# Kernel optimization log

Hardware: AMD Instinct MI355X
Metric: run time of the kernel (lower is better)

## Reference

```python
"""Hybrid parallel-branch decoder layer (Griffin-style gated merge of three token mixers).

Inputs:
  x         (BATCH, SEQ, D_MODEL)  residual stream
  mem       (BATCH, MEM_LEN, D_MODEL) fixed memory tokens
  positions (BATCH, SEQ) int32 absolute positions used by rotary embeddings
  per-layer parameters stacked along a leading DEPTH axis
Output:
  (BATCH, SEQ, D_MODEL)

Per layer: h = RMSNorm(x); one combined input projection of h is partitioned into
  branch A: DSA sparse attention (lightweight ReLU indexer -> top-k key gather) + SiLU gate path
  branch B: multi-head latent attention (low-rank q / kv, decoupled rotary key) + SiLU gate path
  branch M: 4-head cross-attention into the memory tokens + SiLU gate path
  three per-channel sigmoid merge gates (one per branch)
Each branch output * silu(gate path) is projected to D_MODEL, the branches are merged by
their sigmoid gates, and one output projection returns to the residual stream.
"""
import jax, jax.numpy as jnp
from jax import lax
import numpy as np

D_MODEL = 1024
BATCH = 8
SEQ = 2048
DEPTH = 1

MEM_LEN = 256
ROPE_THETA = 500000.0
EPS = 1e-6
NEG = -1e30
Q_BLOCK = 128
N_BRANCH = 3
BRANCH_WIDTH = 512
A_HEADS = 8
A_HEAD_DIM = 64
A_ROT = A_HEAD_DIM // 4
IDX_HEADS = 8
IDX_DIM = 64
TOPK_MAX = 256
B_HEADS = 8
B_NOPE = 64
B_ROPE = 32
B_VDIM = 64
B_QK = B_NOPE + B_ROPE
B_Q_RANK = 384
B_KV_RANK = 256
M_HEADS = 4
M_HEAD_DIM = 128

SPLITS = (
    A_HEADS * A_HEAD_DIM,
    A_HEADS * A_HEAD_DIM,
    A_HEADS * A_HEAD_DIM,
    IDX_HEADS * IDX_DIM,
    IDX_DIM,
    IDX_HEADS,
    BRANCH_WIDTH,
    B_Q_RANK,
    B_KV_RANK,
    B_ROPE,
    BRANCH_WIDTH,
    M_HEADS * M_HEAD_DIM,
    BRANCH_WIDTH,
    N_BRANCH * D_MODEL,
)
D_IN = (4 * A_HEADS * A_HEAD_DIM + IDX_DIM + IDX_HEADS + BRANCH_WIDTH
        + B_Q_RANK + B_KV_RANK + B_ROPE + BRANCH_WIDTH
        + M_HEADS * M_HEAD_DIM + BRANCH_WIDTH + N_BRANCH * D_MODEL)


def rms_norm(x, g):
    xf = x.astype(jnp.float32)
    y = xf * lax.rsqrt(jnp.mean(xf * xf, axis=-1, keepdims=True) + EPS)
    return (y * g.astype(jnp.float32)).astype(x.dtype)


def rope_tables(positions, rot_dim):
    inv_freq = ROPE_THETA ** (-(jnp.arange(0, rot_dim, 2, dtype=jnp.float32) / rot_dim))
    ang = positions.astype(jnp.float32)[..., None] * inv_freq
    return jnp.cos(ang), jnp.sin(ang)


def rotate(x, cos, sin):
    half = x.shape[-1] // 2
    x1 = x[..., :half].astype(jnp.float32)
    x2 = x[..., half:].astype(jnp.float32)
    return jnp.concatenate([x1 * cos - x2 * sin, x2 * cos + x1 * sin], axis=-1).astype(x.dtype)


def partial_rope(x, cos, sin):
    rd = 2 * cos.shape[-1]
    return jnp.concatenate([rotate(x[..., :rd], cos, sin), x[..., rd:]], axis=-1)


def to_blocks(t, nb):
    b = t.shape[0]
    return jnp.moveaxis(t.reshape((b, nb, Q_BLOCK) + t.shape[2:]), 1, 0)


def from_blocks(t):
    t = jnp.moveaxis(t, 0, 1)
    return t.reshape((t.shape[0], t.shape[1] * t.shape[2]) + t.shape[3:])


def dsa_attention(q, k, v, qi, ki, wi):
    """q,k,v (B,S,H,D); qi (B,S,HI,DI); ki (B,S,DI); wi (B,S,HI). Causal top-k sparse attention."""
    b, s, h, d = q.shape
    nb = s // Q_BLOCK
    topk = min(TOPK_MAX, s // 4)
    key_pos = jnp.arange(s)
    ki_f = ki.astype(jnp.float32)
    scale = d ** -0.5

    def one_block(args):
        qb, qib, wib, start = args
        q_pos = start + jnp.arange(Q_BLOCK)
        causal = key_pos[None, :] <= q_pos[:, None]
        dots = jnp.einsum('bqhc,bsc->bhqs', qib.astype(jnp.float32), ki_f) * (IDX_DIM ** -0.5)
        index = jnp.einsum('bhqs,bqh->bqs', jax.nn.relu(dots),
                           wib.astype(jnp.float32) * (IDX_HEADS ** -0.5))
        index = jnp.where(causal[None], index, NEG)
        _, idx = lax.top_k(index, topk)
        valid = idx <= q_pos[None, :, None]
        k_sel = jax.vmap(lambda kb, ib: kb[ib])(k, idx)
        v_sel = jax.vmap(lambda vb, ib: vb[ib])(v, idx)
        sc = jnp.einsum('bqhd,bqkhd->bhqk', qb, k_sel).astype(jnp.float32) * scale
        sc = jnp.where(valid[:, None], sc, NEG)
        p = jax.nn.softmax(sc, axis=-1).astype(v.dtype)
        return jnp.einsum('bhqk,bqkhd->bqhd', p, v_sel)

    starts = jnp.arange(nb) * Q_BLOCK
    out = lax.map(one_block, (to_blocks(q, nb), to_blocks(qi, nb), to_blocks(wi, nb), starts))
    return from_blocks(out)


def causal_attention(q, k, v):
    """Dense causal attention swept over 128-query blocks. q,k (B,S,H,Dq); v (B,S,H,Dv)."""
    b, s, h, dq = q.shape
    nb = s // Q_BLOCK
    key_pos = jnp.arange(s)
    scale = dq ** -0.5

    def one_block(args):
        qb, start = args
        q_pos = start + jnp.arange(Q_BLOCK)
        sc = jnp.einsum('bqhd,bkhd->bhqk', qb, k).astype(jnp.float32) * scale
        sc = jnp.where((key_pos[None, :] <= q_pos[:, None])[None, None], sc, NEG)
        p = jax.nn.softmax(sc, axis=-1).astype(v.dtype)
        return jnp.einsum('bhqk,bkhd->bqhd', p, v)

    starts = jnp.arange(nb) * Q_BLOCK
    return from_blocks(lax.map(one_block, (to_blocks(q, nb), starts)))


def setup_inputs(seed: int = 0) -> dict:
    key = jax.random.key(seed)
    ks = jax.random.split(key, 24)
    f32 = jnp.float32

    def w(k, shape, fan_in):
        return jax.random.normal(k, shape, f32) * (fan_in ** -0.5)

    def gain(k, shape):
        return 1.0 + 0.02 * jax.random.normal(k, shape, f32)

    x = jax.random.normal(ks[0], (BATCH, SEQ, D_MODEL), f32)
    mem = jax.random.normal(ks[1], (BATCH, MEM_LEN, D_MODEL), f32)
    offsets = jax.random.randint(ks[2], (BATCH, 1), 0, 4096, dtype=jnp.int32)
    positions = offsets + jnp.arange(SEQ, dtype=jnp.int32)[None, :]
    return {
        "x": x,
        "mem": mem,
        "positions": positions,
        "g_norm": gain(ks[3], (DEPTH, D_MODEL)),
        "w_in": w(ks[4], (DEPTH, D_MODEL, D_IN), D_MODEL),
        "g_qn_a": gain(ks[5], (DEPTH, A_HEAD_DIM)),
        "g_kn_a": gain(ks[6], (DEPTH, A_HEAD_DIM)),
        "g_cq": gain(ks[7], (DEPTH, B_Q_RANK)),
        "g_ckv": gain(ks[8], (DEPTH, B_KV_RANK)),
        "w_uq": w(ks[9], (DEPTH, B_Q_RANK, B_HEADS * B_QK), B_Q_RANK),
        "w_ukv": w(ks[10], (DEPTH, B_KV_RANK, B_HEADS * (B_NOPE + B_VDIM)), B_KV_RANK),
        "g_qn_b": gain(ks[11], (DEPTH, B_QK)),
        "g_kn_b": gain(ks[12], (DEPTH, B_QK)),
        "g_mem": gain(ks[13], (DEPTH, D_MODEL)),
        "w_mem_kv": w(ks[14], (DEPTH, D_MODEL, 2 * M_HEADS * M_HEAD_DIM), D_MODEL),
        "g_qn_m": gain(ks[15], (DEPTH, M_HEAD_DIM)),
        "g_kn_m": gain(ks[16], (DEPTH, M_HEAD_DIM)),
        "w_branch": w(ks[17], (DEPTH, N_BRANCH, BRANCH_WIDTH, D_MODEL), BRANCH_WIDTH),
        "w_out": w(ks[18], (DEPTH, D_MODEL, D_MODEL), D_MODEL),
    }


def reference(x, mem, positions, g_norm, w_in, g_qn_a, g_kn_a, g_cq, g_ckv, w_uq, w_ukv,
              g_qn_b, g_kn_b, g_mem, w_mem_kv, g_qn_m, g_kn_m, w_branch, w_out):
    b, s, _ = x.shape
    m_len = mem.shape[1]
    cos_a, sin_a = rope_tables(positions, A_ROT)
    cos_b, sin_b = rope_tables(positions, B_ROPE)
    split_at = [int(o) for o in np.cumsum(SPLITS)[:-1]]

    for layer in range(DEPTH):
        h = rms_norm(x, g_norm[layer])
        proj = h @ w_in[layer]
        (q_a, k_a, v_a, q_i, k_i, w_i, z_a, c_q, c_kv, k_rope, z_b, q_m, z_m,
         gate_logits) = jnp.split(proj, split_at, axis=-1)

        q_a = partial_rope(rms_norm(q_a.reshape(b, s, A_HEADS, A_HEAD_DIM), g_qn_a[layer]),
                           cos_a[:, :, None], sin_a[:, :, None])
        k_a = partial_rope(rms_norm(k_a.reshape(b, s, A_HEADS, A_HEAD_DIM), g_kn_a[layer]),
                           cos_a[:, :, None], sin_a[:, :, None])
        v_a = v_a.reshape(b, s, A_HEADS, A_HEAD_DIM)
        q_i = partial_rope(q_i.reshape(b, s, IDX_HEADS, IDX_DIM), cos_a[:, :, None], sin_a[:, :, None])
        k_i = partial_rope(k_i, cos_a, sin_a)
        o_a = dsa_attention(q_a, k_a, v_a, q_i, k_i, w_i)

        q_b = (rms_norm(c_q, g_cq[layer]) @ w_uq[layer]).reshape(b, s, B_HEADS, B_QK)
        kv_b = (rms_norm(c_kv, g_ckv[layer]) @ w_ukv[layer]).reshape(b, s, B_HEADS, B_NOPE + B_VDIM)
        k_nope, v_b = kv_b[..., :B_NOPE], kv_b[..., B_NOPE:]
        k_b = jnp.concatenate(
            [k_nope, jnp.broadcast_to(k_rope[:, :, None, :], (b, s, B_HEADS, B_ROPE))], axis=-1)
        q_b = rms_norm(q_b, g_qn_b[layer])
        k_b = rms_norm(k_b, g_kn_b[layer])
        q_b = jnp.concatenate(
            [q_b[..., :B_NOPE], rotate(q_b[..., B_NOPE:], cos_b[:, :, None], sin_b[:, :, None])], axis=-1)
        k_b = jnp.concatenate(
            [k_b[..., :B_NOPE], rotate(k_b[..., B_NOPE:], cos_b[:, :, None], sin_b[:, :, None])], axis=-1)
        o_b = causal_attention(q_b, k_b, v_b)

        kv_m = (rms_norm(mem, g_mem[layer]) @ w_mem_kv[layer]).reshape(b, m_len, 2, M_HEADS, M_HEAD_DIM)
        k_m = rms_norm(kv_m[:, :, 0], g_kn_m[layer])
        v_m = kv_m[:, :, 1]
        q_m = rms_norm(q_m.reshape(b, s, M_HEADS, M_HEAD_DIM), g_qn_m[layer])
        sc_m = jnp.einsum('bqhd,bmhd->bhqm', q_m, k_m).astype(jnp.float32) * (M_HEAD_DIM ** -0.5)
        p_m = jax.nn.softmax(sc_m, axis=-1).astype(v_m.dtype)
        o_m = jnp.einsum('bhqm,bmhd->bqhd', p_m, v_m)

        ys = jnp.stack([
            o_a.reshape(b, s, BRANCH_WIDTH) * jax.nn.silu(z_a),
            o_b.reshape(b, s, BRANCH_WIDTH) * jax.nn.silu(z_b),
            o_m.reshape(b, s, BRANCH_WIDTH) * jax.nn.silu(z_m),
        ], axis=0)
        branch = jnp.einsum('nbsw,nwd->nbsd', ys, w_branch[layer])
        gates = jax.nn.sigmoid(
            gate_logits.reshape(b, s, N_BRANCH, D_MODEL).astype(jnp.float32)).astype(x.dtype)
        merged = jnp.einsum('bsnd,nbsd->bsd', gates, branch)
        x = x + merged @ w_out[layer]
    return x
```

## Files before the change

kernel.hip:

```cpp
#include <hip/hip_runtime.h>
#include <cstdio>
#include <cstdint>
namespace pg8 {
#define PG8_LAS __attribute__((address_space(3)))
typedef unsigned short bf16_t;
typedef short bf16x8 __attribute__((ext_vector_type(8)));
typedef float f32x4 __attribute__((ext_vector_type(4)));
typedef unsigned u32x4 __attribute__((ext_vector_type(4)));
constexpr int BM = 256, BK = 64, HALF = 128, HTB = HALF * BK * 2  , STAGE_BYTES = 8 * HTB, NXCD = 8, WGM = 8;

__host__ __device__ __forceinline__ int lds_byte(int r, int c) { const int st = (r >> 4) * 2 + (c >> 5), rr = r & 15, cc = c & 31, ob = rr * 64 + cc * 2; return st * 1024 + (ob ^ (((ob >> 9) & 1) << 5)); }
__host__ __device__ __forceinline__ void stage_rc(int b, int& R, int& C) { const int st = b / 1024, sb = b % 1024, swz = sb ^ (((sb >> 9) & 1) << 5); R = (st >> 1) * 16 + swz / 64; C = (st & 1) * 32 + (swz % 64) / 2; }
__host__ __device__ __forceinline__ int perm32(int rho) { const int n = rho >> 4, i = rho & 15; return 8 * (i >> 2) + 4 * n + (i & 3); }

struct Unit { int pm, pn; };
struct Gemm { const bf16_t* A; const bf16_t* Bt; int M, N, K, lda; };

struct StaticOrder {
    int nM, nN, nwg, G, c;
    __host__ __device__ void init(int M, int N, int G_, int c_) { nM = M / BM; nN = N / BM; nwg = nM * nN; G = G_; c = c_; }
    __host__ __device__ bool next(int i, Unit& u) const {
        const long L = (long)i * G + c; if (L >= nwg) return false;
        int wgid = (int)L; { const int q = nwg / NXCD, r = nwg % NXCD, xcd = wgid % NXCD, off = wgid / NXCD; wgid = (xcd < r ? xcd * (q + 1) : r * (q + 1) + (xcd - r) * q) + off; }
        const int nig = WGM * nN, gid = wgid / nig, fm = gid * WGM, gsz = (nM - fm) < WGM ? (nM - fm) : WGM;
// ... 468 lines not shown
        for (int r = 0; r < 32; ++r) { const float v = srow[r]; u[r] = ((valid >> r) & 1u) ? ord_key(v) : 0u; }
#pragma unroll
        for (int si = 0; si < 5; ++si) { const int sft = 16 >> si;
            const unsigned msk = si == 0 ? 0x0000ffffu : (si == 1 ? 0x00ff00ffu : (si == 2 ? 0x0f0f0f0fu : (si == 3 ? 0x33333333u : 0x55555555u)));
#pragma unroll
            for (int k = 0; k < 32; ++k) if (!(k & sft)) { const unsigned tt = ((u[k] >> sft) ^ u[k + sft]) & msk; u[k + sft] ^= tt; u[k] ^= tt << sft; } }
        unsigned alive = valid, sel = 0u; int need = 256;
#pragma unroll
        for (int j = 31; j >= 0; --j) {
            const unsigned ones = alive & u[j];
            const unsigned cl = (unsigned)__popc(ones);
            int c = 0;
#pragma unroll
            for (int bt = 0; bt < 6; ++bt) c += __popcll(__ballot((cl >> bt) & 1u)) << bt;
            if (c >= need) { alive = ones; if (c == need) { sel |= ones; need = 0; break; } }
            else { need -= c; sel |= ones; alive &= ~u[j]; }
        }
        if (need > 0) {
            const int cnt = __popc(alive); int inc = cnt;
#pragma unroll
            for (int d = 1; d < 64; d <<= 1) { const int o = __shfl_up(inc, d); if (lane >= d) inc += o; }
            int k = need - (inc - cnt); k = k < 0 ? 0 : (k > cnt ? cnt : k);
            unsigned m = alive;
            for (int i = 0; i < k; ++i) { const unsigned low = m & (0u - m); sel |= low; m ^= low; }
        }
        mrow[lane] = sel;
    }
    __syncthreads();
}

__device__ __forceinline__ int crow(int r, int hi) { return (r & 3) + 8 * (r >> 2) + 4 * hi; }
template <int DQK, int DV, int MODE, int STRIP = 0>
__device__ __forceinline__ void attn_unit(LAS unsigned char* lds, const bf16* Qb, int qpitch, const bf16* Kb, int kpitch, const bf16* VTb, int skv,
                                          const unsigned* maskb, const bf16* Zb, bf16* Ob, int q0) {
    constexpr int TK = 128, KP = DQK + 8, VP = TK + 8;
    LAS bf16* Ks = (LAS bf16*)lds; LAS bf16* Vs = Ks + TK * KP;
    constexpr int CPR = DQK / 8;
    constexpr int NCK = TK * CPR, NCV = DV * (TK / 8);
    constexpr int RK = (NCK + 511) / 512, RV = (NCV + 511) / 512;
    constexpr int NKS = DQK / 16, NMT = DV / 32;
    int tid_ = threadIdx.x; asm volatile("" : "+v"(tid_));
    const int tid = tid_, lane = tid & 63, w = __builtin_amdgcn_readfirstlane(tid >> 6), r = lane & 31, hh = lane >> 5;
    const int NT = MODE == 0 ? skv / TK : (q0 + 256) / TK;
    const int qlo = q0 + 32 * w;
    bf16x8 qf[NKS];
    { const bf16* qrow = Qb + (size_t)(qlo + r) * qpitch + 8 * hh;
#pragma unroll
      for (int ks = 0; ks < NKS; ++ks) qf[ks] = *(const bf16x8*)(qrow + 16 * ks); }
    f32x16 o[NMT];
#pragma unroll
    for (int mt = 0; mt < NMT; ++mt)
#pragma unroll
        for (int i = 0; i < 16; ++i) o[mt][i] = 0.f;
    float m_run = NEGF, l_run = 0.f;
    v4u kreg[RK], vreg[RV];
#define ATT_PREFETCH(tile_) do { \
        _Pragma("unroll") for (int i_ = 0; i_ < RK; ++i_) { const int c_ = tid + 512 * i_; if (c_ < NCK) { const int row_ = c_ / CPR, cc_ = c_ % CPR; kreg[i_] = *(const v4u*)(Kb + (size_t)(TK * (tile_) + row_) * kpitch + 8 * cc_); } } \
        _Pragma("unroll") for (int i_ = 0; i_ < RV; ++i_) { const int c_ = tid + 512 * i_; if (c_ < NCV) { const int d_ = c_ >> 4, cc_ = c_ & 15; vreg[i_] = *(const v4u*)(VTb + (size_t)d_ * skv + TK * (tile_) + 8 * cc_); } } } while (0)
    if (STRIP != 2) ATT_PREFETCH(0);
    for (int tile = 0; tile < NT; ++tile) {
        __syncthreads();
        if (STRIP != 2) {
#pragma unroll
        for (int i = 0; i < RK; ++i) { const int c = tid + 512 * i; if (c < NCK) { const int row = c / CPR, cc = c % CPR; *(LAS v4u*)(Ks + row * KP + 8 * cc) = kreg[i]; } }
#pragma unroll
        for (int i = 0; i < RV; ++i) { const int c = tid + 512 * i; if (c < NCV) { const int d = c >> 4, cc = c & 15; *(LAS v4u*)(Vs + d * VP + 8 * cc) = vreg[i]; } }
        }
        __syncthreads();
        if (STRIP != 2 && tile + 1 < NT) ATT_PREFETCH(tile + 1);
        __builtin_amdgcn_sched_barrier(0);
        if (STRIP == 1) continue;
#pragma unroll 1
        for (int sub = 0; sub < 2; ++sub) {
        const int t64 = 2 * tile + sub;
        if (MODE != 0 && 64 * t64 > qlo + 31) continue;
        const LAS bf16* Kc = Ks + 64 * sub * KP; const LAS bf16* Vc = Vs + 64 * sub;
        unsigned mw0 = 0u, mw1 = 0u;
        if (MODE == 2) { const v2u mm = *(const v2u*)(maskb + (size_t)(qlo + r) * 64 + 2 * t64); mw0 = mm.x >> (4 * hh); mw1 = mm.y >> (4 * hh); }
        f32x16 s0, s1;
#pragma unroll
        for (int i = 0; i < 16; ++i) { s0[i] = 0.f; s1[i] = 0.f; }
#pragma unroll
        for (int ks = 0; ks < NKS; ++ks) {
            const bf16x8 a0 = *(const LAS bf16x8*)(Kc + r * KP + 16 * ks + 8 * hh);
            const bf16x8 a1 = *(const LAS bf16x8*)(Kc + (32 + r) * KP + 16 * ks + 8 * hh);
            s0 = __builtin_amdgcn_mfma_f32_32x32x16_bf16(a0, qf[ks], s0, 0, 0, 0);
            s1 = __builtin_amdgcn_mfma_f32_32x32x16_bf16(a1, qf[ks], s1, 0, 0, 0);
        }
        if (MODE == 1) {
            if (64 * t64 + 63 > qlo) { const int qg = qlo + r;
#pragma unroll
                for (int i = 0; i < 16; ++i) { const int key = 64 * t64 + crow(i, hh); if (key > qg) s0[i] = NEGF; if (key + 32 > qg) s1[i] = NEGF; } }
        }
        if (MODE == 2) {
#pragma unroll
            for (int i = 0; i < 16; ++i) { const int bit = (i & 3) + 8 * (i >> 2); if (!((mw0 >> bit) & 1u)) s0[i] = NEGF; if (!((mw1 >> bit) & 1u)) s1[i] = NEGF; }
        }
        float mx = s0[0];
#pragma unroll
        for (int i = 1; i < 16; ++i) mx = __builtin_fmaxf(mx, s0[i]);
#pragma unroll
        for (int i = 0; i < 16; ++i) mx = __builtin_fmaxf(mx, s1[i]);
        mx = __builtin_fmaxf(mx, __shfl_xor(mx, 32));
        const float m_new = __builtin_fmaxf(m_run, mx);
        const float alpha = __builtin_amdgcn_exp2f(m_run - m_new);
        m_run = m_new;
        float ls = 0.f;
#pragma unroll
        for (int i = 0; i < 16; ++i) { s0[i] = __builtin_amdgcn_exp2f(s0[i] - m_new); s1[i] = __builtin_amdgcn_exp2f(s1[i] - m_new); ls += s0[i] + s1[i]; }
        l_run = l_run * alpha + ls;
#pragma unroll
        for (int mt = 0; mt < NMT; ++mt)
#pragma unroll
            for (int i = 0; i < 16; ++i) o[mt][i] *= alpha;
        v4u pf[2][2];
#pragma unroll
        for (int s = 0; s < 2; ++s) {
            pf[0][s] = (v4u){pk2(s0[8 * s], s0[8 * s + 1]), pk2(s0[8 * s + 2], s0[8 * s + 3]), pk2(s0[8 * s + 4], s0[8 * s + 5]), pk2(s0[8 * s + 6], s0[8 * s + 7])};
            pf[1][s] = (v4u){pk2(s1[8 * s], s1[8 * s + 1]), pk2(s1[8 * s + 2], s1[8 * s + 3]), pk2(s1[8 * s + 4], s1[8 * s + 5]), pk2(s1[8 * s + 6], s1[8 * s + 7])};
        }
#pragma unroll
        for (int mt = 0; mt < NMT; ++mt)
#pragma unroll
            for (int p = 0; p < 2; ++p)
#pragma unroll
                for (int s = 0; s < 2; ++s) {
                    const LAS bf16* vp = Vc + (32 * mt + r) * VP + 32 * p + 16 * s + 4 * hh;
                    const s16x4 lo = *(const LAS s16x4*)(vp), hi = *(const LAS s16x4*)(vp + 8);
                    const bf16x8 a = (bf16x8){lo[0], lo[1], lo[2], lo[3], hi[0], hi[1], hi[2], hi[3]};
                    o[mt] = __builtin_amdgcn_mfma_f32_32x32x16_bf16(a, __builtin_bit_cast(bf16x8, pf[p][s]), o[mt], 0, 0, 0);
                }
        }
    }
#undef ATT_PREFETCH
    const float l_tot = l_run + __shfl_xor(l_run, 32);
    const float inv = 1.0f / l_tot;
    const size_t row = (size_t)(qlo + r);
#pragma unroll
    for (int mt = 0; mt < NMT; ++mt)
#pragma unroll
        for (int g4 = 0; g4 < 4; ++g4) {
            const int d = 32 * mt + 8 * g4 + 4 * hh;
            float ov[4];
#pragma unroll
            for (int i = 0; i < 4; ++i) ov[i] = o[mt][4 * g4 + i] * inv;
            if (Zb) { const v2u zw = *(const v2u*)(Zb + row * PP + d); const float z[4] = {bflo(zw.x), bfhi(zw.x), bflo(zw.y), bfhi(zw.y)};
#pragma unroll
                for (int i = 0; i < 4; ++i) ov[i] *= z[i] / (1.0f + __expf(-z[i])); }
            v2u ow; ow.x = pk2(ov[0], ov[1]); ow.y = pk2(ov[2], ov[3]);
            *(v2u*)(Ob + row * PP + d) = ow;
        }
}

__device__ __forceinline__ bf16* gate_row(bf16* G0, bf16* G1, size_t row) { return row < 8192 ? G0 + row * 3072 : G1 + (row - 8192) * 3072; }
struct EpiZG {
    static constexpr bool PERM = true, AFTER_DRAIN = false;
    bf16* P; bf16* G0; bf16* G1;
    __device__ __forceinline__ void operator()(const pg8::f32x4 (&acc)[2][2][4][2], const pg8::Unit& u, int wr, int wc, int fr, int fq) const {
        const int row0 = u.pm * 256 + wr * 64 + fr, cl = wc * 32 + 8 * fq;
        const bool isz = u.pn < 4;
        const int ycol = (u.pn < 2 ? C_YA : C_YB) + (u.pn & 1) * 256, gcol = (u.pn - 4) * 256;
#pragma unroll
        for (int ai = 0; ai < 2; ++ai)
#pragma unroll
            for (int m = 0; m < 4; ++m) { const size_t row = (size_t)(row0 + ai * 128 + m * 16);
#pragma unroll
                for (int bj = 0; bj < 2; ++bj) {
                    const pg8::f32x4 v0 = acc[ai][bj][m][0], v1 = acc[ai][bj][m][1];
                    float rr[8] = {v0[0], v0[1], v0[2], v0[3], v1[0], v1[1], v1[2], v1[3]};
                    if (isz) { bf16* dst = P + row * PP + ycol + cl + bj * 128; const v4u old = *(const v4u*)dst; float yv[8]; UNPACK8(old, yv);
#pragma unroll
                        for (int e = 0; e < 8; ++e) rr[e] = yv[e] * (rr[e] / (1.0f + __expf(-rr[e])));
                        *(v4u*)dst = PACK8(rr); }
                    else { bf16* dst = gate_row(G0, G1, row) + gcol + cl + bj * 128;
#pragma unroll
                        for (int e = 0; e < 8; ++e) rr[e] = 1.0f / (1.0f + __expf(-rr[e]));
                        *(v4u*)dst = PACK8(rr); } } }
    }
};
struct EpiMerge {
    static constexpr bool PERM = true, AFTER_DRAIN = false;
    bf16* Mg; bf16* G0; bf16* G1; int nbr;
    __device__ __forceinline__ void operator()(const pg8::f32x4 (&acc)[2][2][4][2], const pg8::Unit& u, int wr, int wc, int fr, int fq) const {
        const int row0 = u.pm * 256 + wr * 64 + fr, col0 = u.pn * 256 + wc * 32 + 8 * fq;
#pragma unroll
        for (int ai = 0; ai < 2; ++ai)
#pragma unroll
            for (int m = 0; m < 4; ++m) { const size_t row = (size_t)(row0 + ai * 128 + m * 16);
#pragma unroll
                for (int bj = 0; bj < 2; ++bj) { const int col = col0 + bj * 128;
                    const v4u gwd = *(const v4u*)(gate_row(G0, G1, row) + nbr * 1024 + col);
                    float gl[8]; UNPACK8(gwd, gl);
                    const pg8::f32x4 v0 = acc[ai][bj][m][0], v1 = acc[ai][bj][m][1];
                    float rr[8] = {v0[0], v0[1], v0[2], v0[3], v1[0], v1[1], v1[2], v1[3]};
#pragma unroll
                    for (int e = 0; e < 8; ++e) rr[e] *= gl[e];
                    bf16* dst = Mg + row * 1024 + col;
                    if (nbr > 0) { const v4u old = *(const v4u*)dst; float ol[8]; UNPACK8(old, ol);
#pragma unroll
                        for (int e = 0; e < 8; ++e) rr[e] += ol[e]; }
                    *(v4u*)dst = PACK8(rr); } }
    }
};
struct EpiOut {
    static constexpr bool PERM = true, AFTER_DRAIN = false;
    const float* X; float* Out;
    __device__ __forceinline__ void operator()(const pg8::f32x4 (&acc)[2][2][4][2], const pg8::Unit& u, int wr, int wc, int fr, int fq) const {
        const int row0 = u.pm * 256 + wr * 64 + fr, col0 = u.pn * 256 + wc * 32 + 8 * fq;
#pragma unroll
        for (int ai = 0; ai < 2; ++ai)
#pragma unroll
            for (int m = 0; m < 4; ++m) { const size_t row = (size_t)(row0 + ai * 128 + m * 16);
#pragma unroll
                for (int bj = 0; bj < 2; ++bj) { const size_t p = row * 1024 + col0 + bj * 128;
                    const f32x4 x0 = *(const f32x4*)(X + p), x1 = *(const f32x4*)(X + p + 4);
                    const pg8::f32x4 a0 = acc[ai][bj][m][0], a1 = acc[ai][bj][m][1];
                    *(f32x4*)(Out + p) = (f32x4){x0[0] + a0[0], x0[1] + a0[1], x0[2] + a0[2], x0[3] + a0[3]};
                    *(f32x4*)(Out + p + 4) = (f32x4){x1[0] + a1[0], x1[1] + a1[1], x1[2] + a1[2], x1[3] + a1[3]}; } }
    }
};

#define XB_TMO      128
#define XB_XCNT(j)  (256  + 64 * (j))
#define XB_XSUB(j)  (1280 + 64 * (j))
#define XB_XGEN(j)  (2304 + 64 * (j))
#define XB_TOP      3328
#define XB_TOPGEN   3392
#define XCD_BAR_WORDS 3456
#define XB_SPIN_CAP (1u << 18)

__device__ __forceinline__ unsigned xb_ld(unsigned* p)              { return __hip_atomic_load(p, __ATOMIC_RELAXED, __HIP_MEMORY_SCOPE_AGENT); }
__device__ __forceinline__ unsigned xb_add(unsigned* p, unsigned v) { return __hip_atomic_fetch_add(p, v, __ATOMIC_RELAXED, __HIP_MEMORY_SCOPE_AGENT); }
__device__ __forceinline__ unsigned xb_xcc_id() { return (unsigned)__builtin_amdgcn_s_getreg((3 << 11) | 20) & 0xFu; }
#define XB_SPIN(cond, bar) do { unsigned _sp = 0; while (cond) { __builtin_amdgcn_s_sleep(1); \
    if ((++_sp & 255u) == 0u) { if (xb_ld(&(bar)[XB_TMO])) break; if (_sp > XB_SPIN_CAP) { atomicAdd(&(bar)[XB_TMO], 1u); break; } } } } while (0)

struct XcdBarrier {
    unsigned* bar; unsigned x;
    volatile LAS unsigned* st;
};

__device__ __forceinline__ XcdBarrier xcd_barrier_post(unsigned* bar, volatile LAS unsigned* st) {
    XcdBarrier b; b.bar = bar; b.x = xb_xcc_id(); b.st = st;
    if (threadIdx.x == 0) (void)xb_add(&bar[XB_XCNT(b.x)], 1u);
    return b;
}
__device__ __forceinline__ void xcd_barrier_complete(unsigned* bar, unsigned x, unsigned& nloc, unsigned& nx) {
    const unsigned G = gridDim.x * gridDim.y * gridDim.z;
    unsigned sum, cnt, mine, sp = 0u;
    for (;;) {
        sum = 0u; cnt = 0u; mine = 0u;
#pragma unroll
        for (unsigned j = 0; j < 16; ++j) { const unsigned c = xb_ld(&bar[XB_XCNT(j)]); sum += c; cnt += (c > 0u) ? 1u : 0u; mine = (j == x) ? c : mine; }
        if (sum == G) break;
        __builtin_amdgcn_s_sleep(1);
        if ((++sp & 255u) == 0u) { if (xb_ld(&bar[XB_TMO])) break; if (sp > XB_SPIN_CAP) { atomicAdd(&bar[XB_TMO], 1u); break; } }
    }
    nloc = mine > 0u ? mine : 1u; nx = cnt > 0u ? cnt : 1u;
}

__device__ __forceinline__ void xcd_barrier(const XcdBarrier& b) {
    asm volatile("s_waitcnt vmcnt(0)" ::: "memory");
    __syncthreads();
    if (threadIdx.x == 0) {
        unsigned* bar = b.bar;
        __builtin_amdgcn_s_waitcnt(0);
        unsigned nloc = b.st[0], nx = b.st[1];
        if (nloc == 0u) { xcd_barrier_complete(bar, b.x, nloc, nx); b.st[0] = nloc; b.st[1] = nx; }
        const unsigned old = xb_add(&bar[XB_XSUB(b.x)], 1u);
        const unsigned gen = old / nloc;
        if (old + 1u == (gen + 1u) * nloc) {
            __builtin_amdgcn_fence(__ATOMIC_RELEASE, "agent");
            asm volatile("s_waitcnt vmcnt(0)" ::: "memory");
            const unsigned og = xb_add(&bar[XB_TOP], 1u);
            const unsigned tg = og / nx;
            if (og + 1u == (tg + 1u) * nx) xb_add(&bar[XB_TOPGEN], 1u);
            else XB_SPIN(xb_ld(&bar[XB_TOPGEN]) == tg, bar);
            __builtin_amdgcn_fence(__ATOMIC_ACQUIRE, "agent");
            xb_add(&bar[XB_XGEN(b.x)], 1u);
            asm volatile("s_waitcnt vmcnt(0)" ::: "memory");
        } else {
            XB_SPIN(xb_ld(&bar[XB_XGEN(b.x)]) == gen, bar);
            __builtin_amdgcn_fence(__ATOMIC_ACQUIRE, "agent");
            asm volatile("s_waitcnt vmcnt(0)" ::: "memory");
        }
    }
    __syncthreads();
}

template <int DQK, int DV, int MODE>
__device__ __forceinline__ void att_call(bool strip, LAS unsigned char* lds, const bf16* Qb, int qpitch, const bf16* Kb, int kpitch, const bf16* VTb, int skv, const unsigned* maskb, const bf16* Zb, bf16* Ob, int q0) {
    if (ATT_STRIP != 0 && strip) attn_unit<DQK, DV, MODE, ATT_STRIP>(lds, Qb, qpitch, Kb, kpitch, VTb, skv, maskb, Zb, Ob, q0);
    else attn_unit<DQK, DV, MODE, 0>(lds, Qb, qpitch, Kb, kpitch, VTb, skv, maskb, Zb, Ob, q0);
}
struct Args { const float* in[19]; const int* pos; float* out; unsigned char* ws; };
typedef const __attribute__((address_space(4))) Args* kargs_t;
#define PHASE_BEGIN \
    kargs_t ap_ = (kargs_t)__builtin_amdgcn_kernarg_segment_ptr(); asm volatile("" : "+s"(ap_)); \
    int tid = threadIdx.x; asm volatile("" : "+v"(tid)); \
    const int lane = tid & 63, wave = __builtin_amdgcn_readfirstlane(tid >> 6), G = gridDim.x, NGW = G * 8, gw = blockIdx.x * 8 + wave; \
    unsigned char* const ws = ap_->ws; unsigned char* const dob = (unsigned char*)ap_->out; const int* const pos = ap_->pos; float* const outp = ap_->out; unsigned* const ctl = (unsigned*)(ws + WS_CTL); \
    const float* const x = ap_->in[0]; const float* const mem = ap_->in[1]; \
    const float* const g_norm = ap_->in[3]; const float* const w_in = ap_->in[4]; const float* const g_qn_a = ap_->in[5]; const float* const g_kn_a = ap_->in[6]; \
    const float* const g_cq = ap_->in[7]; const float* const g_ckv = ap_->in[8]; const float* const w_uq = ap_->in[9]; const float* const w_ukv = ap_->in[10]; \
    const float* const g_qn_b = ap_->in[11]; const float* const g_kn_b = ap_->in[12]; const float* const g_mem = ap_->in[13]; const float* const w_mem_kv = ap_->in[14]; \
    const float* const g_qn_m = ap_->in[15]; const float* const g_kn_m = ap_->in[16]; const float* const w_branch = ap_->in[17]; const float* const w_out = ap_->in[18]; \
    bf16* const WinT = (bf16*)(ws + WS_WIN); bf16* const WuqT = (bf16*)(ws + WS_WUQ); bf16* const WukvT = (bf16*)(ws + WS_WUKV); bf16* const WmemT = (bf16*)(ws + WS_WMEM); \
    bf16* const WbrT = (bf16*)(ws + WS_WBR); bf16* const WoutT = (bf16*)(ws + WS_WOUT); \
    float* const ropeA = (float*)(ws + WS_ROPEA); float* const ropeB = (float*)(ws + WS_ROPEB); \
    bf16* const MN = (bf16*)(ws + WS_MN); bf16* const KVM = (bf16*)(ws + WS_KVM); bf16* const VTM = (bf16*)(ws + WS_VTM); \
    float* const WI = (float*)(ws + WS_WI); unsigned* const MASK = (unsigned*)(ws + WS_MASK); \
    bf16* const VTA = (bf16*)(dob + DO_VTA); bf16* const VTB = (bf16*)(dob + DO_VTB); bf16* const KB = (bf16*)(dob + DO_KB); \
    bf16* const Hh = (bf16*)(ws + WS_H); bf16* const MG = (bf16*)(ws + WS_H); bf16* const QB = (bf16*)(ws + WS_QB); \
    bf16* const KVB = (bf16*)(ws + WS_KVB); bf16* const GT0 = (bf16*)(dob + DO_G0); bf16* const GT1 = (bf16*)(ws + WS_G1); bf16* const P = (bf16*)(ws + WS_P); \
    (void)lane; (void)NGW; (void)gw; (void)ctl; \
    (void)pos; (void)outp; (void)x; (void)mem; (void)g_norm; (void)w_in; (void)g_qn_a; (void)g_kn_a; (void)g_cq; (void)g_ckv; (void)w_uq; (void)w_ukv; (void)g_qn_b; (void)g_kn_b; (void)g_mem; (void)w_mem_kv; \
    (void)g_qn_m; (void)g_kn_m; (void)w_branch; (void)w_out; (void)WinT; (void)WuqT; (void)WukvT; (void)WmemT; (void)WbrT; (void)WoutT; (void)ropeA; (void)ropeB; (void)MN; (void)KVM; (void)VTM; (void)WI; (void)MASK; \
    (void)VTA; (void)VTB; (void)Hh; (void)KB; (void)QB; (void)KVB; (void)MG; (void)GT0; (void)GT1; (void)P
#define GRID_BARRIER() do { kargs_t bp_ = (kargs_t)__builtin_amdgcn_kernarg_segment_ptr(); asm volatile("" : "+s"(bp_)); \
    XcdBarrier b_; b_.bar = (unsigned*)(bp_->ws + WS_CTL) + 4096; b_.x = xb_xcc_id(); b_.st = (volatile LAS unsigned*)(lds + LDS_BYTES - 32); xcd_barrier(b_); } while (0)

__global__ void __launch_bounds__(512, 2) fwd_kernel(Args a) {
    extern __shared__ __attribute__((aligned(16))) unsigned char lds_raw[];
    LAS unsigned char* const lds = (LAS unsigned char*)lds_raw;
    volatile LAS int* const slot = (volatile LAS int*)(lds + LDS_SLOT);
    if (threadIdx.x < 16) ((LAS unsigned*)(lds + LDS_BYTES - 64))[threadIdx.x] = 0u;
    __syncthreads();
    (void)xcd_barrier_post((unsigned*)(a.ws + WS_CTL) + 4096, (volatile LAS unsigned*)(lds + LDS_BYTES - 32));

    for (int rep = 0; rep < REP_P0; ++rep) { PHASE_BEGIN;
        LAS float* scr = (LAS float*)(lds + wave * 16384);
        constexpr int I_IN = 16 * (NP / 32), I_UQ = 6 * 24, I_UKV = 4 * 32, I_MEM = 16 * 32, I_BR = 8 * 32, I_OUT = 16 * 32;
        constexpr int NITEMS = I_IN + I_UQ + I_UKV + I_MEM + 3 * I_BR + I_OUT;
        for (int it = gw; it < NITEMS; it += NGW) {
            int r = it;
            if (r < I_IN) { transpose_item<true>(w_in, 1024, DIN, NP, WinT, scr, r, lane); continue; } r -= I_IN;
            if (r < I_UQ) { transpose_item<false>(w_uq, 384, 768, 768, WuqT, scr, r, lane); continue; } r -= I_UQ;
            if (r < I_UKV) { transpose_item<false>(w_ukv, 256, 1024, 1024, WukvT, scr, r, lane); continue; } r -= I_UKV;
            if (r < I_MEM) { transpose_item<false>(w_mem_kv, 1024, 1024, 1024, WmemT, scr, r, lane); continue; } r -= I_MEM;
            if (r < 3 * I_BR) { const int nb = r / I_BR; transpose_item<false>(w_branch + (size_t)nb * 512 * 1024, 512, 1024, 1024, WbrT + (size_t)nb * 1024 * 512, scr, r % I_BR, lane); continue; } r -= 3 * I_BR;
            transpose_item<false>(w_out, 1024, 1024, 1024, WoutT, scr, r, lane);
        }
        for (int idx = blockIdx.x * 512 + tid; idx < TT * 24; idx += G * 512) {
            const int t = idx / 24, i = idx % 24; const float pf = (float)pos[t];
            if (i < 8) { const float ang = pf * INVA[i]; ropeA[t * 16 + i] = cosf(ang); ropeA[t * 16 + 8 + i] = sinf(ang); }
            else { const int j = i - 8; const float ang = pf * INVB[j]; ropeB[t * 32 + j] = cosf(ang); ropeB[t * 32 + 16 + j] = sinf(ang); }
        }
        for (int m = gw; m < NB * MEML; m += NGW) rms_row_1024(mem + (size_t)m * DM, g_mem, MN + (size_t)m * DM, lane);
        for (int rp = 0; rp < REP_PH; ++rp)
        for (int m = gw; m < TT; m += NGW) rms_row_1024(x + (size_t)m * DM, g_norm, Hh + (size_t)m * DM, lane);
    }
    GRID_BARRIER();
    for (int es = 0; es < EXTRA_SYNCS; ++es) GRID_BARRIER();

    for (int rep = 0; rep < REP_G1; ++rep) { PHASE_BEGIN;
        pg8::Gemm g{Hh, WinT, TT, PP, 1024, 1024}; pg8::StaticOrder S; S.init(TT, PP, G, (int)blockIdx.x);
        pg8::EpiBf16<0> E{P, PP, nullptr, 0, 0, 1.f};
        pg8::gemm_phase<pg8::EpiBf16<0>, pg8::StaticOrder, true, true>(lds, g, S, E);
    }
    { PHASE_BEGIN;
        pg8::Gemm g{MN, WmemT, NB * MEML, 1024, 1024, 1024}; pg8::StaticOrder S; S.init(NB * MEML, 1024, G, (int)((blockIdx.x + 64) % G));
        pg8::EpiBf16<0> E{KVM, 1024, nullptr, 0, 0, 1.f};
        pg8::gemm_phase<pg8::EpiBf16<0>, pg8::StaticOrder, true, true>(lds, g, S, E);
    }
    GRID_BARRIER();
    { PHASE_BEGIN;
        float ga[8], gk[8], gq[8], gc[8], gm[8];
#pragma unroll
        for (int j = 0; j < 8; ++j) { ga[j] = g_qn_a[8 * (lane & 7) + j]; gk[j] = g_kn_a[8 * (lane & 7) + j]; gm[j] = g_qn_m[8 * (lane & 15) + j]; gq[j] = lane < 48 ? g_cq[8 * lane + j] : 0.f; gc[j] = lane < 32 ? g_ckv[8 * lane + j] : 0.f; }
        for (int dp = 0; dp < DUMMY_POST1; ++dp)
            for (int m = gw; m < TT; m += NGW)
                post1_row(P + (size_t)m * PP, QB + (size_t)(m & 1023) * 4096, ropeA + (size_t)m * 16, ga, gk, gq, gc, gm, (float*)KVB + (size_t)m * 8, lane);
        for (int m = gw; m < TT; m += NGW)
            post1_row(P + (size_t)m * PP, P + (size_t)m * PP, ropeA + (size_t)m * 16, ga, gk, gq, gc, gm, WI + (size_t)m * 8, lane);
        for (int rt = 0; rt < REP_TR; ++rt)
        transpose_v(P, PP, C_VA, 64, 8, 64, SEQ, NB, VTA, gw, NGW, lane);
        for (int m = gw; m < NB * MEML; m += NGW) km_row(KVM + (size_t)m * 1024, g_kn_m, lane);
        for (int rt = 0; rt < REP_TR; ++rt)
        transpose_v(KVM, 1024, 512, 128, 4, 128, MEML, NB, VTM, gw, NGW, lane);
    }
    GRID_BARRIER();
    for (int rep = 0; rep < REP_G2; ++rep) { PHASE_BEGIN;
        pg8::Gemm g{P + C_CQ, WuqT, TT, 768, 384, PP}; pg8::StaticOrder S; S.init(TT, 768, G, (int)blockIdx.x);
        pg8::EpiBf16<0> E{QB, 768, nullptr, 0, 0, 1.f};
        pg8::gemm_phase<pg8::EpiBf16<0>, pg8::StaticOrder, true, true>(lds, g, S, E);
    }
    for (int rep = 0; rep < REP_G2; ++rep) { PHASE_BEGIN;
        pg8::Gemm g{P + C_CKV, WukvT, TT, 1024, 256, PP}; pg8::StaticOrder S; S.init(TT, 1024, G, (int)((blockIdx.x + 192) % G));
        pg8::EpiBf16<0> E{KVB, 1024, nullptr, 0, 0, 1.f};
        pg8::gemm_phase<pg8::EpiBf16<0>, pg8::StaticOrder, true, true>(lds, g, S, E);
    }
    for (int rep = 0; rep < REP_IDX; ++rep) { if (rep > 0) GRID_BARRIER();
        PHASE_BEGIN;
        unsigned* const q_idx = ctl + 64 * (0 + 4 * rep);
        for (;;) {
            const int u = next_unit(q_idx, slot);
            if (u >= NB * 128) break;
            const int tb = 127 - (u >> 3), bb = u & 7;
            indexer_unit((LAS float*)lds, P, WI, MASK, bb, tb);
        }
    }
    GRID_BARRIER();
    { PHASE_BEGIN;
        LAS float* scr = (LAS float*)(lds + wave * 8192);
        float gqv[12], gkv[12];
#pragma unroll
        for (int e = 0; e < 12; ++e) { gqv[e] = g_qn_b[12 * (lane & 7) + e]; gkv[e] = g_kn_b[12 * (lane & 7) + e]; }
        for (int dp = 0; dp < DUMMY_POST2; ++dp)
            for (int m = gw; m < TT; m += NGW)
                post2_row(QB + (size_t)m * 768, (bf16*)MASK + (size_t)(m & 1023) * 768, KVB + (size_t)m * 1024, P + (size_t)m * PP, (bf16*)MASK + (size_t)(1024 + (m & 1023)) * 768, ropeB + (size_t)m * 32, gqv, gkv, scr, lane);
        for (int m = gw; m < TT; m += NGW)
            post2_row(QB + (size_t)m * 768, QB + (size_t)m * 768, KVB + (size_t)m * 1024, P + (size_t)m * PP, KB + (size_t)m * 768, ropeB + (size_t)m * 32, gqv, gkv, scr, lane);
        for (int rt = 0; rt < REP_TR; ++rt)
        transpose_v(KVB, 1024, 64, 128, 8, 64, SEQ, NB, VTB, gw, NGW, lane);
    }
    GRID_BARRIER();
    for (int rep = 0; rep < REP_ATT; ++rep) { if (rep > 0) GRID_BARRIER();
        PHASE_BEGIN;
        unsigned* const q_att = ctl + 64 * (1 + 4 * rep);
        for (;;) {
            const int u = next_unit(q_att, slot);
            if (u >= 1280) break;
            if (u < 1024) {
                const int qb = 7 - (u >> 7), wi = u & 127, bh = wi & 63, bb = bh >> 3, h = bh & 7;
                const size_t r0 = (size_t)bb * SEQ;
                if (wi < 64) att_call<96, 64, 1>(rep == 0 && REP_ATT > 1, lds, QB + r0 * 768 + h * 96, 768, KB + r0 * 768 + h * 96, 768, VTB + (size_t)((bb * 8 + h) * 64) * SEQ, SEQ, nullptr,
                                                  nullptr, P + r0 * PP + C_YB + h * 64, qb * 256);
                else att_call<64, 64, 2>(rep == 0 && REP_ATT > 1, lds, P + r0 * PP + C_QA + h * 64, PP, P + r0 * PP + C_KA + h * 64, PP, VTA + (size_t)((bb * 8 + h) * 64) * SEQ, SEQ, MASK + r0 * 64,
                                          nullptr, P + r0 * PP + C_YA + h * 64, qb * 256);
            } else {
                const int v = u - 1024, qb = v & 7, bh = v >> 3, bb = bh >> 2, h = bh & 3;
                const size_t r0 = (size_t)bb * SEQ;
                att_call<128, 128, 0>(rep == 0 && REP_ATT > 1, lds, P + r0 * PP + C_QM + h * 128, PP, KVM + (size_t)bb * MEML * 1024 + h * 128, 1024, VTM + (size_t)((bb * 4 + h) * 128) * MEML, MEML, nullptr,
                                       P + r0 * PP + C_ZM + h * 128, P + r0 * PP + C_YM + h * 128, qb * 256);
            }
        }
    }
    GRID_BARRIER();
    for (int rep = 0; rep < 1; ++rep) { PHASE_BEGIN;
        pg8::Gemm g{Hh, WinT + (size_t)PP * 1024, TT, NZG, 1024, 1024}; pg8::StaticOrder S; S.init(TT, NZG, G, (int)blockIdx.x);
        EpiZG E{P, GT0, GT1};
        pg8::gemm_phase<EpiZG, pg8::StaticOrder, true, true>(lds, g, S, E);
    }
    GRID_BARRIER();
    for (int nbr = 0; nbr < 3 * REP_G4; ++nbr) { const int nb = nbr % 3; PHASE_BEGIN;
        pg8::Gemm g{P + (nb == 0 ? C_YA : (nb == 1 ? C_YB : C_YM)), WbrT + (size_t)nb * 1024 * 512, TT, 1024, 512, PP}; pg8::StaticOrder S; S.init(TT, 1024, G, (int)blockIdx.x);
        EpiMerge E{MG, GT0, GT1, nb};
        pg8::gemm_phase<EpiMerge, pg8::StaticOrder, true, true>(lds, g, S, E);
    }
    GRID_BARRIER();
    for (int rep = 0; rep < REP_G5; ++rep) { PHASE_BEGIN;
        pg8::Gemm g{MG, WoutT, TT, 1024, 1024, 1024}; pg8::StaticOrder S; S.init(TT, 1024, G, (int)blockIdx.x);
        EpiOut E{x, outp};
        pg8::gemm_phase<EpiOut, pg8::StaticOrder, true, true>(lds, g, S, E);
    }
}

extern "C" void kernel_launch(void* const* d_in, const int* in_sizes, int n_in, void* d_out, int out_size, void* d_ws, size_t ws_size, hipStream_t stream) {
    static int grid = 0;
    if (grid == 0) {
        if (n_in != 19 || out_size != TT * DM || ws_size < WS_END) { fprintf(stderr, "kernel_launch: unexpected problem (n_in %d, out %d, ws %zu); nothing launched\n", n_in, out_size, ws_size); grid = -1; return; }
        int dev = 0, cus = 0, per_cu = 0;
        if (hipGetDevice(&dev) != hipSuccess || hipDeviceGetAttribute(&cus, hipDeviceAttributeMultiprocessorCount, dev) != hipSuccess) { grid = -1; return; }
        if (hipFuncSetAttribute((const void*)fwd_kernel, hipFuncAttributeMaxDynamicSharedMemorySize, LDS_BYTES) != hipSuccess) { fprintf(stderr, "kernel_launch: hipFuncSetAttribute failed\n"); grid = -1; return; }
        if (hipOccupancyMaxActiveBlocksPerMultiprocessor(&per_cu, (const void*)fwd_kernel, 512, LDS_BYTES) != hipSuccess || per_cu < 1) { fprintf(stderr, "kernel_launch: occupancy query reports %d blocks per CU\n", per_cu); (void)hipGetLastError(); grid = -1; return; }
        grid = cus;
    }
    if (grid < 0) return;
    (void)hipMemsetAsync((char*)d_ws + WS_CTL, 0, 65536, stream);
    Args a{};
    for (int i = 0; i < 19; ++i) a.in[i] = (const float*)d_in[i];
    a.pos = (const int*)d_in[2]; a.out = (float*)d_out; a.ws = (unsigned char*)d_ws;
    hipLaunchKernelGGL(fwd_kernel, dim3(grid), dim3(512), LDS_BYTES, stream, a);
    const hipError_t e = hipPeekAtLastError();
    if (e != hipSuccess) fprintf(stderr, "kernel_launch: launch failed: %s (grid %d)\n", hipGetErrorString(e), grid);
}
```

Before: 892.4 us.

## Software-pipeline causal attention units with register-staged loads and 4-deep LDS ring

Adds a new attention routine for the DSA and MLA branches. It prefetches K/V tiles into registers two tiles ahead, stages them into a 4-buffer LDS ring, and overlaps the next tile's QK MFMAs with the previous tile's PV and the current softmax. The goal is to hide global-load and LDS latency behind matrix math inside the persistent attention phase. In exchange it raises register pressure, holding two sets of load registers plus two score tiles. It also drops the rep/warmup flag path and keeps issuing trailing tile loads and barriers up to NT, so every wave stays in sync across the block.

Measured after the change: 878.8 us. Within noise of the previous version (-1.5%).

```diff
diff --git a/kernel.hip b/kernel.hip
--- a/kernel.hip
+++ b/kernel.hip
@@ -644,6 +644,109 @@
         }
 }
 
+template <int DQK, int MODE>
+__device__ __forceinline__ void attn_unit_pipe(LAS unsigned char* lds, const bf16* Qb, int qpitch, const bf16* Kb, int kpitch, const bf16* VTb, int skv,
+                                               const unsigned* maskb, bf16* Ob, int q0) {
+    constexpr int DV = 64, KP = DQK + 8, VP = 72, BUFE = 64 * KP + DV * VP;
+    constexpr int CPR = DQK / 8, NCK = 64 * CPR, NCV = DV * 8, RK = (NCK + 511) / 512, RV = (NCV + 511) / 512, NKS = DQK / 16, NMT = DV / 32;
+    static_assert(NCV == 512 && (NCK == 512 || NCK == 768), "staging map");
+    int tid_ = threadIdx.x; asm volatile("" : "+v"(tid_));
+    const int tid = tid_, lane = tid & 63, w = __builtin_amdgcn_readfirstlane(tid >> 6), r = lane & 31, hh = lane >> 5;
+    const int NT = (q0 + 256) / 64;
+    const int qlo = q0 + 32 * w;
+    const int NTw = ((qlo + 31) >> 6) + 1;
+    int krow[RK], kcc[RK];
+#pragma unroll
+    for (int i = 0; i < RK; ++i) { int c = tid + 512 * i; if (c >= NCK) c -= 256; krow[i] = c / CPR; kcc[i] = c % CPR; }
+    const int vd = tid >> 3, vcc = tid & 7;
+    bf16x8 qf[NKS];
+    { const bf16* qrow = Qb + (size_t)(qlo + r) * qpitch + 8 * hh;
+#pragma unroll
+      for (int ks = 0; ks < NKS; ++ks) qf[ks] = *(const bf16x8*)(qrow + 16 * ks); }
+    f32x16 o[NMT];
+#pragma unroll
+    for (int mt = 0; mt < NMT; ++mt)
+#pragma unroll
+        for (int i = 0; i < 16; ++i) o[mt][i] = 0.f;
+    float m_run = NEGF, l_run = 0.f, alpha = 1.f;
+    v4u kreg[2][RK], vreg[2][RV]; v2u mset[2];
+    const unsigned* mrowp = MODE == 2 ? maskb + (size_t)(qlo + r) * 64 : nullptr;
+#define PL_LOAD(S_, tile_) do { const int tl_ = (tile_) < NT ? (tile_) : NT - 1; \
+        if (MODE == 2) { const int mt_ = (tile_) >= 2 ? ((tile_) - 2 < 32 ? (tile_) - 2 : 31) : 0; mset[S_] = *(const v2u*)(mrowp + 2 * mt_); }     \
+        _Pragma("unroll") for (int i_ = 0; i_ < RK; ++i_) kreg[S_][i_] = *(const v4u*)(Kb + (size_t)(64 * tl_ + krow[i_]) * kpitch + 8 * kcc[i_]); \
+        vreg[S_][0] = *(const v4u*)(VTb + (size_t)vd * skv + 64 * tl_ + 8 * vcc); } while (0)
+#define PL_STAGE(S_, buf_) do { LAS bf16* Kd_ = (LAS bf16*)lds + (buf_) * BUFE; LAS bf16* Vd_ = Kd_ + 64 * KP; \
+        _Pragma("unroll") for (int i_ = 0; i_ < RK; ++i_) *(LAS v4u*)(Kd_ + krow[i_] * KP + 8 * kcc[i_]) = kreg[S_][i_]; \
+        *(LAS v4u*)(Vd_ + vd * VP + 8 * vcc) = vreg[S_][0]; } while (0)
+#define PL_QK(t_, D0_, D1_) do { const LAS bf16* Kc_ = (const LAS bf16*)lds + ((t_) & 3) * BUFE; \
+        _Pragma("unroll") for (int i_ = 0; i_ < 16; ++i_) { D0_[i_] = 0.f; D1_[i_] = 0.f; } \
+        _Pragma("unroll") for (int ks_ = 0; ks_ < NKS; ++ks_) { \
+            const bf16x8 a0_ = *(const LAS bf16x8*)(Kc_ + r * KP + 16 * ks_ + 8 * hh); const bf16x8 a1_ = *(const LAS bf16x8*)(Kc_ + (32 + r) * KP + 16 * ks_ + 8 * hh); \
+            D0_ = __builtin_amdgcn_mfma_f32_32x32x16_bf16(a0_, qf[ks_], D0_, 0, 0, 0); D1_ = __builtin_amdgcn_mfma_f32_32x32x16_bf16(a1_, qf[ks_], D1_, 0, 0, 0); } } while (0)
+#define PL_PV(t_) do { const LAS bf16* Vc_ = (const LAS bf16*)lds + ((t_) & 3) * BUFE + 64 * KP; \
+        _Pragma("unroll") for (int mt_ = 0; mt_ < NMT; ++mt_) _Pragma("unroll") for (int i_ = 0; i_ < 16; ++i_) o[mt_][i_] *= alpha; \
+        _Pragma("unroll") for (int mt_ = 0; mt_ < NMT; ++mt_) _Pragma("unroll") for (int p_ = 0; p_ < 2; ++p_) _Pragma("unroll") for (int s_ = 0; s_ < 2; ++s_) { \
+            const LAS bf16* vp_ = Vc_ + (32 * mt_ + r) * VP + 32 * p_ + 16 * s_ + 4 * hh; \
+            const s16x4 lo_ = *(const LAS s16x4*)(vp_), hi_ = *(const LAS s16x4*)(vp_ + 8); \
+            const bf16x8 a_ = (bf16x8){lo_[0], lo_[1], lo_[2], lo_[3], hi_[0], hi_[1], hi_[2], hi_[3]}; \
+            o[mt_] = __builtin_amdgcn_mfma_f32_32x32x16_bf16(a_, __builtin_bit_cast(bf16x8, pf[p_][s_]), o[mt_], 0, 0, 0); } } while (0)
+#define PL_SOFTMAX(t_, C0_, C1_, MK_, CAUSAL_) do { \
+        if (MODE == 2) { const unsigned w0_ = (MK_).x >> (4 * hh), w1_ = (MK_).y >> (4 * hh); \
+            _Pragma("unroll") for (int i_ = 0; i_ < 16; ++i_) { const int bit_ = (i_ & 3) + 8 * (i_ >> 2); if (!((w0_ >> bit_) & 1u)) C0_[i_] = NEGF; if (!((w1_ >> bit_) & 1u)) C1_[i_] = NEGF; } } \
+        if (CAUSAL_) { const int qg_ = qlo + r; \
+            _Pragma("unroll") for (int i_ = 0; i_ < 16; ++i_) { const int key_ = 64 * (t_) + crow(i_, hh); if (key_ > qg_) C0_[i_] = NEGF; if (key_ + 32 > qg_) C1_[i_] = NEGF; } } \
+        float mx_ = C0_[0]; \
+        _Pragma("unroll") for (int i_ = 1; i_ < 16; ++i_) mx_ = __builtin_fmaxf(mx_, C0_[i_]); \
+        _Pragma("unroll") for (int i_ = 0; i_ < 16; ++i_) mx_ = __builtin_fmaxf(mx_, C1_[i_]); \
+        mx_ = __builtin_fmaxf(mx_, __shfl_xor(mx_, 32)); \
+        const float mn_ = __builtin_fmaxf(m_run, mx_); alpha = __builtin_amdgcn_exp2f(m_run - mn_); m_run = mn_; \
+        float ls_ = 0.f; \
+        _Pragma("unroll") for (int i_ = 0; i_ < 16; ++i_) { C0_[i_] = __builtin_amdgcn_exp2f(C0_[i_] - mn_); C1_[i_] = __builtin_amdgcn_exp2f(C1_[i_] - mn_); ls_ += C0_[i_] + C1_[i_]; } \
+        l_run = l_run * alpha + ls_; \
+        _Pragma("unroll") for (int s_ = 0; s_ < 2; ++s_) { \
+            pf[0][s_] = (v4u){pk2(C0_[8 * s_], C0_[8 * s_ + 1]), pk2(C0_[8 * s_ + 2], C0_[8 * s_ + 3]), pk2(C0_[8 * s_ + 4], C0_[8 * s_ + 5]), pk2(C0_[8 * s_ + 6], C0_[8 * s_ + 7])}; \
+            pf[1][s_] = (v4u){pk2(C1_[8 * s_], C1_[8 * s_ + 1]), pk2(C1_[8 * s_ + 2], C1_[8 * s_ + 3]), pk2(C1_[8 * s_ + 4], C1_[8 * s_ + 5]), pk2(C1_[8 * s_ + 6], C1_[8 * s_ + 7])}; } } while (0)
+#define PL_IO(t_, S_) do { PL_STAGE(S_, ((t_) + 2) & 3); PL_LOAD(S_, (t_) + 4); } while (0)
+#define PL_STEADY(t_, S_) do { const v2u mk_ = mset[S_]; PL_IO(t_, S_); if (MODE == 2) { asm volatile("" :: "v"(mk_.x), "v"(mk_.y)); } \
+        PL_QK((t_) + 1, n0, n1); PL_PV((t_) - 1); PL_SOFTMAX(t_, c0, c1, mk_, false); c0 = n0; c1 = n1; __syncthreads(); } while (0)
+#define PL_TAIL(t_, S_) do { const v2u mk_ = mset[S_]; PL_IO(t_, S_); if ((t_) >= 1) PL_PV((t_) - 1); PL_SOFTMAX(t_, c0, c1, mk_, MODE == 1); PL_PV(t_); __syncthreads(); } while (0)
+    f32x16 c0, c1, n0, n1; v4u pf[2][2];
+    PL_LOAD(0, 0); PL_LOAD(1, 1);
+    PL_STAGE(0, 0); PL_STAGE(1, 1);
+    PL_LOAD(0, 2); PL_LOAD(1, 3);
+    __syncthreads();
+    PL_QK(0, c0, c1);
+    int t = 0;
+    if (NTw >= 2) {
+        { const v2u mk_ = mset[0]; PL_IO(0, 0); PL_QK(1, n0, n1); PL_SOFTMAX(0, c0, c1, mk_, false); c0 = n0; c1 = n1; __syncthreads(); }
+        for (t = 1; t + 1 < NTw; ) {
+            PL_STEADY(t, 1); ++t;
+            if (t + 1 < NTw) { PL_STEADY(t, 0); ++t; }
+        }
+    }
+    if (t & 1) PL_TAIL(t, 1); else PL_TAIL(t, 0);
+    for (++t; t < NT; ++t) { if (t & 1) PL_IO(t, 1); else PL_IO(t, 0); __syncthreads(); }
+#undef PL_LOAD
+#undef PL_STAGE
+#undef PL_QK
+#undef PL_PV
+#undef PL_SOFTMAX
+#undef PL_IO
+#undef PL_STEADY
+#undef PL_TAIL
+    const float l_tot = l_run + __shfl_xor(l_run, 32);
+    const float inv = 1.0f / l_tot;
+    const size_t row = (size_t)(qlo + r);
+#pragma unroll
+    for (int mt = 0; mt < NMT; ++mt)
+#pragma unroll
+        for (int g4 = 0; g4 < 4; ++g4) {
+            const int d = 32 * mt + 8 * g4 + 4 * hh;
+            v2u ow; ow.x = pk2(o[mt][4 * g4] * inv, o[mt][4 * g4 + 1] * inv); ow.y = pk2(o[mt][4 * g4 + 2] * inv, o[mt][4 * g4 + 3] * inv);
+            *(v2u*)(Ob + row * PP + d) = ow;
+        }
+}
+
 __device__ __forceinline__ bf16* gate_row(bf16* G0, bf16* G1, size_t row) { return row < 8192 ? G0 + row * 3072 : G1 + (row - 8192) * 3072; }
 struct EpiZG {
     static constexpr bool PERM = true, AFTER_DRAIN = false;
@@ -916,10 +1019,10 @@
             if (u < 1024) {
                 const int qb = 7 - (u >> 7), wi = u & 127, bh = wi & 63, bb = bh >> 3, h = bh & 7;
                 const size_t r0 = (size_t)bb * SEQ;
-                if (wi < 64) att_call<96, 64, 1>(rep == 0 && REP_ATT > 1, lds, QB + r0 * 768 + h * 96, 768, KB + r0 * 768 + h * 96, 768, VTB + (size_t)((bb * 8 + h) * 64) * SEQ, SEQ, nullptr,
-                                                  nullptr, P + r0 * PP + C_YB + h * 64, qb * 256);
-                else att_call<64, 64, 2>(rep == 0 && REP_ATT > 1, lds, P + r0 * PP + C_QA + h * 64, PP, P + r0 * PP + C_KA + h * 64, PP, VTA + (size_t)((bb * 8 + h) * 64) * SEQ, SEQ, MASK + r0 * 64,
-                                          nullptr, P + r0 * PP + C_YA + h * 64, qb * 256);
+                if (wi < 64) attn_unit_pipe<96, 1>(lds, QB + r0 * 768 + h * 96, 768, KB + r0 * 768 + h * 96, 768, VTB + (size_t)((bb * 8 + h) * 64) * SEQ, SEQ, nullptr,
+                                                   P + r0 * PP + C_YB + h * 64, qb * 256);
+                else attn_unit_pipe<64, 2>(lds, P + r0 * PP + C_QA + h * 64, PP, P + r0 * PP + C_KA + h * 64, PP, VTA + (size_t)((bb * 8 + h) * 64) * SEQ, SEQ, MASK + r0 * 64,
+                                           P + r0 * PP + C_YA + h * 64, qb * 256);
             } else {
                 const int v = u - 1024, qb = v & 7, bh = v >> 3, bb = bh >> 2, h = bh & 3;
                 const size_t r0 = (size_t)bb * SEQ;
```
